# Kernel optimization log

Measured on AMD Instinct MI355X. Metric: run time of the kernel, lower is better.

Reference implementation:

```python
import jax
import jax.numpy as jnp
from jax import lax
import numpy as np

D_MODEL = 2048
BATCH = 4
SEQ = 4096
DEPTH = 2
DEC_BATCH = 8
DEC_SEQ = 16
PAST_LEN = 1024

CHUNK = 64
Q_BLOCK = 128
D_MIX = D_MODEL
D_A = D_MIX // 2
H_A = 4
DV_A = D_A // H_A
DK_A = DV_A // 2
D_B = D_MIX - D_A
H_B = 8
DH_B = D_B // H_B
D_FF = 4 * D_MODEL
N_GATES = 2 * H_A + H_B
ALPHA = (2 * DEPTH) ** 0.25
BETA = (8 * DEPTH) ** -0.25
LN_EPS = 1e-5
HEAD_NORM_EPS = 1e-6
IN_WIDTHS = (H_A * DK_A, H_A * DK_A, D_A, D_A, H_A, H_A, D_B, D_B, D_B, H_B)
N_IN = sum(IN_WIDTHS)
SPLIT_POINTS = tuple(int(s) for s in np.cumsum(IN_WIDTHS)[:-1])


def layer_norm(x, g, b):
    xf = x.astype(jnp.float32)
    mu = jnp.mean(xf, axis=-1, keepdims=True)
    var = jnp.mean(jnp.square(xf - mu), axis=-1, keepdims=True)
    y = (xf - mu) * lax.rsqrt(var + LN_EPS) * g.astype(jnp.float32) + b.astype(jnp.float32)
    return y.astype(x.dtype)


def heads_first(t, n_heads):
    b, l, _ = t.shape
    return t.reshape(b, l, n_heads, -1).transpose(0, 2, 1, 3).astype(jnp.float32)


def mlstm_chunk(carry, inp):
    c, n, m = carry
    q, k, v, ig, lf = inp
    cl = q.shape[2]
    b = jnp.cumsum(lf, axis=-1)
    causal = jnp.tril(jnp.ones((cl, cl), dtype=bool))
    d = jnp.where(causal, b[..., :, None] - b[..., None, :] + ig[..., None, :], -jnp.inf)
    g = b + m[..., None]
    m_t = jnp.maximum(g, jnp.max(d, axis=-1))
    w_inter = jnp.exp(g - m_t)
    s = jnp.einsum('bhtk,bhsk->bhts', q, k) * jnp.exp(d - m_t[..., None])
    num = w_inter[..., None] * jnp.einsum('bhvk,bhtk->bhtv', c, q) + jnp.einsum('bhts,bhsv->bhtv', s, v)
    den = w_inter * jnp.einsum('bhk,bhtk->bht', n, q) + jnp.sum(s, axis=-1)
    h = num / jnp.maximum(jnp.abs(den), jnp.exp(-m_t))[..., None]
    m_new = m_t[..., -1]
    a = jnp.exp(b[..., -1:] - b + ig - m_new[..., None])
    decay = jnp.exp(b[..., -1] + m - m_new)
    c_new = decay[..., None, None] * c + jnp.einsum('bhs,bhsv,bhsk->bhvk', a, v, k)
    n_new = decay[..., None] * n + jnp.einsum('bhs,bhsk->bhk', a, k)
    return (c_new, n_new, m_new), h


def mlstm_sequence(q, k, v, ig, lf, c0, n0, m0):
    bsz, nh, l, _ = q.shape
    cl = min(CHUNK, l)
    nc = l // cl

    def to_chunks(t):
        return jnp.moveaxis(t.reshape(t.shape[:2] + (nc, cl) + t.shape[3:]), 2, 0)

    carry0 = (c0.astype(jnp.float32), n0.astype(jnp.float32), m0.astype(jnp.float32))
    xs = (to_chunks(q), to_chunks(k), to_chunks(v), to_chunks(ig), to_chunks(lf))
    (c, n, m), h = lax.scan(mlstm_chunk, carry0, xs)
    h = jnp.moveaxis(h, 0, 2).reshape(bsz, nh, l, -1)
    return h, c, n, m


def mlstm_mixer(qa, ka, va, oa, ig, lf, g_head, c0, n0, m0):
    bsz, l, _ = qa.shape
    q = heads_first(qa, H_A) * (DK_A ** -0.5)
    k = heads_first(ka, H_A)
    v = heads_first(va, H_A)
    h, c, n, m = mlstm_sequence(q, k, v, ig.transpose(0, 2, 1), lf.transpose(0, 2, 1), c0, n0, m0)
    h = h * lax.rsqrt(jnp.mean(jnp.square(h), axis=-1, keepdims=True) + HEAD_NORM_EPS)
    h = h.transpose(0, 2, 1, 3).reshape(bsz, l, D_A) * g_head.astype(jnp.float32)
    h = h * jax.nn.sigmoid(oa.astype(jnp.float32))
    return h.astype(qa.dtype), c, n, m


def fox_attend(q, fq, pos_q, k, v, fk):
    logits = jnp.einsum('bthd,bshd->bhts', q, k, preferred_element_type=jnp.float32) * (DH_B ** -0.5)
    logits = logits + fq.transpose(0, 2, 1)[..., :, None] - fk.transpose(0, 2, 1)[..., None, :]
    visible = jnp.arange(k.shape[1])[None, :] <= pos_q[:, None]
    p = jax.nn.softmax(jnp.where(visible, logits, -jnp.inf), axis=-1)
    return jnp.einsum('bhts,bshd->bthd', p.astype(v.dtype), v)


def fox_prompt(q, k, v, lf):
    bsz, l, nh, dh = q.shape
    f = jnp.cumsum(lf, axis=1)

    def block(i):
        start = i * Q_BLOCK
        qb = lax.dynamic_slice_in_dim(q, start, Q_BLOCK, axis=1)
        fb = lax.dynamic_slice_in_dim(f, start, Q_BLOCK, axis=1)
        return fox_attend(qb, fb, start + jnp.arange(Q_BLOCK), k, v, f)

    out = lax.map(block, jnp.arange(l // Q_BLOCK))
    return jnp.moveaxis(out, 0, 1).reshape(bsz, l, nh * dh)


def fox_sample(q, k, v, lf, ck, cv, clf):
    bsz, l, nh, dh = q.shape
    past = ck.shape[1]
    k_all = jnp.concatenate([ck.astype(k.dtype), k], axis=1)
    v_all = jnp.concatenate([cv.astype(v.dtype), v], axis=1)
    f = jnp.cumsum(jnp.concatenate([clf.astype(jnp.float32), lf], axis=1), axis=1)
    out = fox_attend(q, f[:, past:], past + jnp.arange(l), k_all, v_all, f)
    return out.reshape(bsz, l, nh * dh)


def trunk_layer(x, past, w_in, b_gates, g_mlstm, w_out, ln1_g, ln1_b, w_up, w_down, ln2_g, ln2_b):
    bsz, l, _ = x.shape
    qa, ka, va, oa, ia, fa, qb, kb, vb, fb = jnp.split(x @ w_in, SPLIT_POINTS, axis=-1)
    gates = jnp.concatenate([ia, fa, fb], axis=-1).astype(jnp.float32) + b_gates.astype(jnp.float32)
    ig = gates[..., :H_A]
    lfa = jax.nn.log_sigmoid(gates[..., H_A:2 * H_A])
    lfb = jax.nn.log_sigmoid(gates[..., 2 * H_A:])
    qb = qb.reshape(bsz, l, H_B, DH_B)
    kb = kb.reshape(bsz, l, H_B, DH_B)
    vb = vb.reshape(bsz, l, H_B, DH_B)
    if past is None:
        c0 = jnp.zeros((bsz, H_A, DV_A, DK_A), jnp.float32)
        n0 = jnp.zeros((bsz, H_A, DK_A), jnp.float32)
        m0 = jnp.zeros((bsz, H_A), jnp.float32)
        h_b = fox_prompt(qb, kb, vb, lfb)
    else:
        ck, cv, clf, c0, n0, m0 = past
        h_b = fox_sample(qb, kb, vb, lfb, ck, cv, clf)
    h_a, c, n, m = mlstm_mixer(qa, ka, va, oa, ig, lfa, g_mlstm, c0, n0, m0)
    mix = jnp.concatenate([h_a, h_b.astype(h_a.dtype)], axis=-1) @ w_out
    x1 = layer_norm(ALPHA * x + mix, ln1_g, ln1_b)
    ff = jnp.square(jax.nn.relu(x1 @ w_up)) @ w_down
    y = layer_norm(ALPHA * x1 + ff, ln2_g, ln2_b)
    dt = x.dtype
    return y, (kb, vb, lfb.astype(dt), c.astype(dt), n.astype(dt), m.astype(dt))


def stack_field(states, i):
    return jnp.stack([s[i] for s in states], axis=0)


def setup_inputs(seed: int = 0) -> dict:
    key = jax.random.key(seed)
    ks = jax.random.split(key, 20)
    nrm = jax.random.normal
    f32 = jnp.float32
    x_prompt = nrm(ks[0], (BATCH, SEQ, D_MODEL), f32)
    x_sample = nrm(ks[1], (DEC_BATCH, DEC_SEQ, D_MODEL), f32)
    cache_fox_k = nrm(ks[2], (DEPTH, DEC_BATCH, PAST_LEN, H_B, DH_B), f32)
    cache_fox_v = nrm(ks[3], (DEPTH, DEC_BATCH, PAST_LEN, H_B, DH_B), f32)
    cache_fox_logf = jax.nn.log_sigmoid(3.0 + nrm(ks[4], (DEPTH, DEC_BATCH, PAST_LEN, H_B), f32))
    state_mlstm_c = 0.1 * nrm(ks[5], (DEPTH, DEC_BATCH, H_A, DV_A, DK_A), f32)
    state_mlstm_n = 0.1 * nrm(ks[6], (DEPTH, DEC_BATCH, H_A, DK_A), f32)
    state_mlstm_m = 1.0 + 0.5 * nrm(ks[7], (DEPTH, DEC_BATCH, H_A), f32)
    w_in = nrm(ks[8], (DEPTH, D_MODEL, N_IN), f32) * (D_MODEL ** -0.5)
    gate_base = jnp.concatenate([jnp.full((H_A,), -1.0, f32),
                                 jnp.linspace(3.0, 6.0, H_A, dtype=f32),
                                 jnp.linspace(1.0, 5.0, H_B, dtype=f32)])
    b_gates = gate_base[None, :] + 0.1 * nrm(ks[9], (DEPTH, N_GATES), f32)
    g_mlstm = 1.0 + 0.01 * nrm(ks[10], (DEPTH, D_A), f32)
    w_out = nrm(ks[11], (DEPTH, D_MIX, D_MODEL), f32) * (D_MIX ** -0.5 * BETA)
    ln1_g = 1.0 + 0.01 * nrm(ks[12], (DEPTH, D_MODEL), f32)
    ln1_b = 0.01 * nrm(ks[13], (DEPTH, D_MODEL), f32)
    w_up = nrm(ks[14], (DEPTH, D_MODEL, D_FF), f32) * (D_MODEL ** -0.5)
    w_down = nrm(ks[15], (DEPTH, D_FF, D_MODEL), f32) * (D_FF ** -0.5 * BETA)
    ln2_g = 1.0 + 0.01 * nrm(ks[16], (DEPTH, D_MODEL), f32)
    ln2_b = 0.01 * nrm(ks[17], (DEPTH, D_MODEL), f32)
    return {'x_prompt': x_prompt, 'x_sample': x_sample,
            'cache_fox_k': cache_fox_k, 'cache_fox_v': cache_fox_v, 'cache_fox_logf': cache_fox_logf,
            'state_mlstm_c': state_mlstm_c, 'state_mlstm_n': state_mlstm_n, 'state_mlstm_m': state_mlstm_m,
            'w_in': w_in, 'b_gates': b_gates, 'g_mlstm': g_mlstm, 'w_out': w_out,
            'ln1_g': ln1_g, 'ln1_b': ln1_b, 'w_up': w_up, 'w_down': w_down,
            'ln2_g': ln2_g, 'ln2_b': ln2_b}


def reference(x_prompt, x_sample, cache_fox_k, cache_fox_v, cache_fox_logf, state_mlstm_c,
              state_mlstm_n, state_mlstm_m, w_in, b_gates, g_mlstm, w_out, ln1_g, ln1_b,
              w_up, w_down, ln2_g, ln2_b):
    yp = x_prompt
    ys = x_sample
    new_p = []
    new_s = []
    for layer in range(DEPTH):
        weights = (w_in[layer], b_gates[layer], g_mlstm[layer], w_out[layer], ln1_g[layer],
                   ln1_b[layer], w_up[layer], w_down[layer], ln2_g[layer], ln2_b[layer])
        yp, st_p = trunk_layer(yp, None, *weights)
        past = (cache_fox_k[layer], cache_fox_v[layer], cache_fox_logf[layer],
                state_mlstm_c[layer], state_mlstm_n[layer], state_mlstm_m[layer])
        ys, st_s = trunk_layer(ys, past, *weights)
        new_p.append(st_p)
        new_s.append(st_s)
    fox_k_p = stack_field(new_p, 0)
    fox_v_p = stack_field(new_p, 1)
    fox_logf_p = stack_field(new_p, 2)
    mlstm_c_p = stack_field(new_p, 3)
    mlstm_n_p = stack_field(new_p, 4)
    mlstm_m_p = stack_field(new_p, 5)
    fox_k_s = stack_field(new_s, 0)
    fox_v_s = stack_field(new_s, 1)
    fox_logf_s = stack_field(new_s, 2)
    mlstm_c_s = stack_field(new_s, 3)
    mlstm_n_s = stack_field(new_s, 4)
    mlstm_m_s = stack_field(new_s, 5)
    return (yp, ys, fox_k_p, fox_v_p, fox_logf_p, mlstm_c_p, mlstm_n_p, mlstm_m_p,
            fox_k_s, fox_v_s, fox_logf_s, mlstm_c_s, mlstm_n_s, mlstm_m_s)
```

## Files before the change

### kernel.hip

```cpp
#include <hip/hip_runtime.h>
#include <hip/hip_cooperative_groups.h>
#include <cstdio>
#include <cstdint>
namespace cg = cooperative_groups;

constexpr int DM = 2048, NBATCH = 4, SEQ = 4096, MP = NBATCH * SEQ;
constexpr int SBATCH = 8, SLEN = 16, MS = SBATCH * SLEN;
constexpr int MT = MP + MS, MPAD = 16640;
constexpr int PAST = 1024, HA = 4, DVA = 256, DKA = 128, HB = 8, DHB = 128, DFF = 8192;
constexpr int NP = 6144;
constexpr int NIN = 6400, NINSRC = 6160;
constexpr int PC_QA = 0, PC_KA = 512, PC_VA = 1024, PC_OA = 2048, PC_QB = 3072, PC_KB = 4096, PC_VB = 5120;
constexpr float ALPHA = 1.4142135623730951f;
constexpr float LN_EPS = 1e-5f, HN_EPS = 1e-6f;
constexpr float LOG2E = 1.4426950408889634f;
constexpr float QA_SCALE = 0.08838834764831845f;
constexpr float QB_SCALE = 0.08838834764831845f * 1.4426950408889634f;

constexpr size_t O_YP = 0, O_YS = O_YP + (size_t)MP * DM, O_KP = O_YS + (size_t)MS * DM, O_VP = O_KP + (size_t)2 * MP * 1024,
                 O_LFP = O_VP + (size_t)2 * MP * 1024, O_CP = O_LFP + (size_t)2 * MP * 8, O_NP = O_CP + (size_t)2 * 4 * 4 * 256 * 128,
                 O_MP = O_NP + (size_t)2 * 4 * 4 * 128, O_KS = O_MP + 32, O_VS = O_KS + (size_t)2 * MS * 1024, O_LFS = O_VS + (size_t)2 * MS * 1024,
                 O_CS = O_LFS + (size_t)2 * MS * 8, O_NS = O_CS + (size_t)2 * 8 * 4 * 256 * 128, O_MS = O_NS + (size_t)2 * 8 * 4 * 128, O_END = O_MS + 64;

constexpr size_t MiB = 1u << 20;
// ... 245 lines not shown
#pragma unroll
        for (int ai = 0; ai < 2; ++ai)
#pragma unroll
            for (int m = 0; m < 4; ++m) { const size_t off = (size_t)(row0 + ai * 128 + m * 16) * DM + col0;
#pragma unroll
                for (int bj = 0; bj < 2; ++bj) { const u32x4 r = *(const GAS u32x4*)(R + off + bj * 128);
                    f32x4 v0 = acc[ai][bj][m][0], v1 = acc[ai][bj][m][1];
                    v0[0] += ALPHA * bflo(r.x); v0[1] += ALPHA * bfhi(r.x); v0[2] += ALPHA * bflo(r.y); v0[3] += ALPHA * bfhi(r.y);
                    v1[0] += ALPHA * bflo(r.z); v1[1] += ALPHA * bfhi(r.z); v1[2] += ALPHA * bflo(r.w); v1[3] += ALPHA * bfhi(r.w);
                    u32x4 w; w.x = pkbf(v0[0], v0[1]); w.y = pkbf(v0[2], v0[3]); w.z = pkbf(v1[0], v1[1]); w.w = pkbf(v1[2], v1[3]);
                    *(GAS u32x4*)(Z + off + bj * 128) = w; } }
    }
};
struct EpiPart {
    static constexpr bool PERM = true, AFTER_DRAIN = false;
    float* part;
    __device__ __forceinline__ void operator()(const f32x4 (&acc)[2][2][4][2], const pg8::Unit& u, int wr, int wc, int fr, int fq) const {
        const int r0 = wr * 64 + fr, col0 = u.pn * 256 + wc * 32 + 8 * fq;
#pragma unroll
        for (int m = 0; m < 4; ++m) { float* dst = part + ((size_t)u.pk * MS + r0 + m * 16) * DM + col0;
#pragma unroll
            for (int bj = 0; bj < 2; ++bj) { *(GAS f32x4*)(dst + bj * 128) = acc[0][bj][m][0]; *(GAS f32x4*)(dst + bj * 128 + 4) = acc[0][bj][m][1]; } }
    }
};
struct EpiUp {
    static constexpr bool PERM = true, AFTER_DRAIN = false;
    bf16_t* H;
    __device__ __forceinline__ void operator()(const f32x4 (&acc)[2][2][4][2], const pg8::Unit& u, int wr, int wc, int fr, int fq) const {
        const int row0 = u.pm * 256 + wr * 64 + fr, col0 = u.pn * 256 + wc * 32 + 8 * fq;
#pragma unroll
        for (int ai = 0; ai < 2; ++ai)
#pragma unroll
            for (int m = 0; m < 4; ++m) { const size_t off = (size_t)(row0 + ai * 128 + m * 16) * DFF + col0;
#pragma unroll
                for (int bj = 0; bj < 2; ++bj) { f32x4 v0 = acc[ai][bj][m][0], v1 = acc[ai][bj][m][1];
#pragma unroll
                    for (int i = 0; i < 4; ++i) { const float a = fmaxf(v0[i], 0.f), b = fmaxf(v1[i], 0.f); v0[i] = a * a; v1[i] = b * b; }
                    u32x4 w; w.x = pkbf(v0[0], v0[1]); w.y = pkbf(v0[2], v0[3]); w.z = pkbf(v1[0], v1[1]); w.w = pkbf(v1[2], v1[3]);
                    *(GAS u32x4*)(H + off + bj * 128) = w; } }
    }
};

#define LDS_WAIT() asm volatile("s_waitcnt lgkmcnt(0)" ::: "memory")
__device__ __forceinline__ float scan_sum64(float x, int lane) {
#pragma unroll
    for (int o = 1; o < 64; o <<= 1) { const float y = __shfl_up(x, o); if (lane >= o) x += y; }
    return x;
}
__device__ __forceinline__ float scan_max64(float x, int lane) {
#pragma unroll
    for (int o = 1; o < 64; o <<= 1) { const float y = __shfl_up(x, o); if (lane >= o) x = fmaxf(x, y); }
    return x;
}
__device__ __forceinline__ float wave_sum64(float v) {
#pragma unroll
    for (int o = 1; o < 64; o <<= 1) v += __shfl_xor(v, o);
    return v;
}

__device__ __forceinline__ float xsum32(float x) { auto rr = __builtin_amdgcn_permlane32_swap(__float_as_uint(x), __float_as_uint(x), false, false); return __uint_as_float(rr[0]) + __uint_as_float(rr[1]); }
__device__ __forceinline__ float xmax32(float x) { auto rr = __builtin_amdgcn_permlane32_swap(__float_as_uint(x), __float_as_uint(x), false, false); return fmaxf(__uint_as_float(rr[0]), __uint_as_float(rr[1])); }
__device__ __forceinline__ float dpp_f(float x, const int ctrl_sel) {
    const int v = __float_as_int(x); int r;
    if (ctrl_sel == 0) r = __builtin_amdgcn_update_dpp(v, v, 0xB1, 0xF, 0xF, false);
    else if (ctrl_sel == 1) r = __builtin_amdgcn_update_dpp(v, v, 0x4E, 0xF, 0xF, false);
    else r = __builtin_amdgcn_update_dpp(v, v, 0x141, 0xF, 0xF, false);
    return __int_as_float(r);
}
__device__ __forceinline__ float bperm_f(int srclane, float x) { return __int_as_float(__builtin_amdgcn_ds_bpermute(srclane << 2, __float_as_int(x))); }
__device__ __forceinline__ float scan_sum64l(float x, int lane) {
#pragma unroll
    for (int o = 1; o < 64; o <<= 1) { const float y = bperm_f(lane - o, x); if (lane >= o) x += y; }
    return x;
}
__device__ __forceinline__ float scan_max64l(float x, int lane) {
#pragma unroll
    for (int o = 1; o < 64; o <<= 1) { const float y = bperm_f(lane - o, x); if (lane >= o) x = fmaxf(x, y); }
    return x;
}
__device__ __forceinline__ f32x16 mfma32(bf16x8 a, bf16x8 b, f32x16 c) { return __builtin_amdgcn_mfma_f32_32x32x16_bf16(a, b, c, 0, 0, 0); }
__device__ __forceinline__ f32x4 mfma16(bf16x8 a, bf16x8 b, f32x4 c) { return __builtin_amdgcn_mfma_f32_16x16x32_bf16(a, b, c, 0, 0, 0); }
__device__ __forceinline__ float fexp2(float x) { return __builtin_amdgcn_exp2f(x); }

struct Args { const float* in[18]; float* out; unsigned char* ws; int ph_lo, ph_hi; };
struct TItem { const float* W; bf16_t* WT; int Nsrc, K, nblk, r; bool inmap; };
__device__ __forceinline__ TItem ti_decode(const Args& a, int layer, int it) {
    unsigned char* ws = as_global(a.ws);
    constexpr int I_IN = 32 * 200, I_OUT = 32 * 64, I_UP = 32 * 256;
    TItem t; int r = it;
    if (r < I_IN) { t.W = as_global(a.in[8]) + (size_t)layer * DM * NINSRC; t.WT = (bf16_t*)(ws + WS_WIN); t.Nsrc = NINSRC; t.K = DM; t.nblk = 200; t.r = r; t.inmap = true; return t; } r -= I_IN;
    if (r < I_OUT) { t.W = as_global(a.in[11]) + (size_t)layer * DM * DM; t.WT = (bf16_t*)(ws + (layer ? WS_WOUT2 : WS_WOUT)); t.Nsrc = DM; t.K = DM; t.nblk = 64; t.r = r; t.inmap = false; return t; } r -= I_OUT;
    if (r < I_UP) { t.W = as_global(a.in[14]) + (size_t)layer * DM * DFF; t.WT = (bf16_t*)(ws + (layer ? WS_WUP2 : WS_WUP)); t.Nsrc = DFF; t.K = DM; t.nblk = 256; t.r = r; t.inmap = false; return t; } r -= I_UP;
    t.W = as_global(a.in[15]) + (size_t)layer * DFF * DM; t.WT = (bf16_t*)(ws + WS_WDN); t.Nsrc = DM; t.K = DFF; t.nblk = 64; t.r = r; t.inmap = false; return t;
}
__device__ __forceinline__ int ti_srccol(const TItem& t, int lane) { const int nd = 32 * (t.r % t.nblk) + (lane & 31);
    return t.inmap ? (nd < 3072 ? nd : (nd < 6144 ? nd + 8 : (nd < 6152 ? nd - 3072 : (nd < 6160 ? nd : -1)))) : nd; }
__device__ __forceinline__ void ti_load(const TItem& t, int lane, float (&v)[32]) {
    const int k0 = 64 * (t.r / t.nblk), sc = ti_srccol(t, lane);
    const GAS float* wp = (const GAS float*)t.W + (size_t)(k0 + (lane >> 5)) * t.Nsrc + (sc >= 0 ? sc : 0);
#pragma unroll
    for (int i = 0; i < 32; ++i) v[i] = wp[(size_t)(2 * i) * t.Nsrc];
}
__device__ __forceinline__ void ti_finish(const TItem& t, int lane, LAS float* scr, const float (&v)[32]) {
    const int k0 = 64 * (t.r / t.nblk), n0 = 32 * (t.r % t.nblk), sc = ti_srccol(t, lane);
#pragma unroll
    for (int i = 0; i < 32; ++i) scr[(2 * i + (lane >> 5)) * 33 + (lane & 31)] = sc >= 0 ? v[i] : 0.f;
    LDS_WAIT();
    const int c = lane & 7;
#pragma unroll
    for (int j = 0; j < 4; ++j) { const int n = (lane >> 3) + 8 * j; const LAS float* s = scr + (8 * c) * 33 + n;
        u32x4 o; o.x = pkbf(s[0 * 33], s[1 * 33]); o.y = pkbf(s[2 * 33], s[3 * 33]); o.z = pkbf(s[4 * 33], s[5 * 33]); o.w = pkbf(s[6 * 33], s[7 * 33]);
        *(GAS u32x4*)(t.WT + (size_t)(n0 + n) * t.K + k0 + 8 * c) = o; }
    LDS_WAIT();
}
__device__ __forceinline__ void convert_weights(const Args& a, int layer, LAS float* scr, int gw, int NGW, int lane, int it_end = 1 << 30) {
    constexpr int I_ALL = 32 * 200 + 32 * 64 + 32 * 256 + 128 * 64;
    const int it_stop = it_end < I_ALL ? it_end : I_ALL;
    if (gw >= it_stop) return;
    float va[32], vb[32];
    TItem cur = ti_decode(a, layer, gw); ti_load(cur, lane, va);
    for (int it = gw; it < it_stop; it += NGW) {
        const bool more = it + NGW < it_stop; TItem nxt = cur;
        if (more) { nxt = ti_decode(a, layer, it + NGW); ti_load(nxt, lane, vb); }
        ti_finish(cur, lane, scr, va);
        if (more) {
#pragma unroll
            for (int i = 0; i < 32; ++i) va[i] = vb[i]; }
        cur = nxt;
    }
}
__device__ __forceinline__ void convert_x(const Args& a, int gw, int NGW, int lane) {
    bf16_t* XB = (bf16_t*)(as_global(a.ws) + WS_XB);
    f32x4 xr[8];
#define CX_LOAD(row_) do { const GAS f32x4* x_ = (const GAS f32x4*)((row_) < MP ? as_global(a.in[0]) + (size_t)(row_) * DM : as_global(a.in[1]) + (size_t)((row_) - MP) * DM) + lane; _Pragma("unroll") for (int j = 0; j < 8; ++j) xr[j] = x_[64 * j]; } while (0)
    if (gw < MT) CX_LOAD(gw);
    for (int row = gw; row < MPAD; row += NGW) {
        GAS u32x2* o = (GAS u32x2*)(XB + (size_t)row * DM) + lane;
        if (row < MT) { u32x2 w[8];
#pragma unroll
            for (int j = 0; j < 8; ++j) { w[j].x = pkbf(xr[j][0], xr[j][1]); w[j].y = pkbf(xr[j][2], xr[j][3]); }
            if (row + NGW < MT) CX_LOAD(row + NGW);
#pragma unroll
            for (int j = 0; j < 8; ++j) o[64 * j] = w[j]; }
        else {
#pragma unroll
            for (int j = 0; j < 8; ++j) o[64 * j] = (u32x2){0u, 0u}; }
    }
#undef CX_LOAD
}
__device__ __forceinline__ void ln_phase(const bf16_t* Z, const bf16_t* RES, const float* part, int nsl, const float* g, const float* b, bf16_t* XB, float* outp, float* outs, int gw, int NGW, int lane) {
    f32x4 gv[8], bv[8];
#pragma unroll
    for (int j = 0; j < 8; ++j) { gv[j] = ((const GAS f32x4*)g)[lane + 64 * j]; bv[j] = ((const GAS f32x4*)b)[lane + 64 * j]; }
    u32x2 zr[8];
#define LN_LOAD(row_) do { const GAS u32x2* z_ = (const GAS u32x2*)(((row_) < MP ? Z : RES) + (size_t)(row_) * DM) + lane; _Pragma("unroll") for (int j = 0; j < 8; ++j) zr[j] = z_[64 * j]; } while (0)
    if (gw < MT) LN_LOAD(gw);
    for (int row = gw; row < MT; row += NGW) {
        f32x4 v[8]; float s = 0.f;
        const float sc = row < MP ? 1.0f : ALPHA;
#pragma unroll
        for (int j = 0; j < 8; ++j) v[j] = (f32x4){sc * bflo(zr[j].x), sc * bfhi(zr[j].x), sc * bflo(zr[j].y), sc * bfhi(zr[j].y)};
        if (row + NGW < MT) LN_LOAD(row + NGW);
        if (row >= MP) {
            for (int sl = 0; sl < nsl; ++sl) { const GAS f32x4* p = (const GAS f32x4*)(part + ((size_t)sl * MS + (row - MP)) * DM) + lane;
#pragma unroll
                for (int j = 0; j < 8; ++j) v[j] += p[64 * j]; } }
#pragma unroll
        for (int j = 0; j < 8; ++j) s += (v[j][0] + v[j][1]) + (v[j][2] + v[j][3]);
        const float mean = wave_sum64(s) * (1.f / DM); float s2 = 0.f;
#pragma unroll
        for (int j = 0; j < 8; ++j) { v[j] = v[j] - mean; s2 += (v[j][0] * v[j][0] + v[j][1] * v[j][1]) + (v[j][2] * v[j][2] + v[j][3] * v[j][3]); }
        const float rstd = 1.0f / sqrtf(wave_sum64(s2) * (1.f / DM) + LN_EPS);
#pragma unroll
        for (int j = 0; j < 8; ++j) v[j] = v[j] * rstd * gv[j] + bv[j];
        if (XB) { GAS u32x2* o = (GAS u32x2*)(XB + (size_t)row * DM) + lane;
#pragma unroll
            for (int j = 0; j < 8; ++j) { u32x2 w; w.x = pkbf(v[j][0], v[j][1]); w.y = pkbf(v[j][2], v[j][3]); o[64 * j] = w; } }
        if (outp) { GAS f32x4* o = (GAS f32x4*)(row < MP ? outp + (size_t)row * DM : outs + (size_t)(row - MP) * DM) + lane;
#pragma unroll
            for (int j = 0; j < 8; ++j) o[64 * j] = v[j]; }
    }
#undef LN_LOAD
}

constexpr int AT_K = 0, AT_V = 34816, AT_NF = 75776, AT_SCR = 92160, AVP = 320;
__device__ __forceinline__ void fox_prompt_unit(LAS char* L, const bf16_t* P, const float* lfT, bf16_t* MIX, int b, int h, int qb, const int wv) {
    const int tid = opaque_tid(wv), lane = tid & 63, wid = __builtin_amdgcn_readfirstlane(tid >> 6), r32 = lane & 31, hi = lane >> 5, i16 = lane & 15, cb = (lane >> 4) & 1;
    const int qend = 256 * (qb + 1), NT = 4 * (qb + 1);
    const size_t rowb = (size_t)b * SEQ;
    LAS float* nfk = (LAS float*)(L + AT_NF); LAS float* scr = (LAS float*)(L + AT_SCR);
    {
        float v[8]; const bool act = 8 * tid < qend;
        if (act) { const GAS f32x4* src = (const GAS f32x4*)(lfT + (size_t)(b * 8 + h) * 4096 + 8 * tid); const f32x4 a = src[0], c = src[1];
            v[0] = a[0]; v[1] = a[1]; v[2] = a[2]; v[3] = a[3]; v[4] = c[0]; v[5] = c[1]; v[6] = c[2]; v[7] = c[3]; }
        else {
#pragma unroll
            for (int i = 0; i < 8; ++i) v[i] = 0.f; }
#pragma unroll
        for (int i = 1; i < 8; ++i) v[i] += v[i - 1];
        const float tot = v[7]; const float x = scan_sum64(tot, lane);
        if (lane == 63) scr[wid] = x;
        __syncthreads();
        float off = 0.f;
        for (int w = 0; w < wid; ++w) off += scr[w];
        const float base = off + x - tot;
        if (act) {
#pragma unroll
            for (int i = 0; i < 8; ++i) nfk[8 * tid + i] = -(base + v[i]) * LOG2E; }
    }
    const bf16_t* Kg = P + rowb * NP + PC_KB + h * 128; const bf16_t* Vg = P + rowb * NP + PC_VB + h * 128;
    u32x4 kr[2], vr[2];
#define AT_LOAD(t) do { _Pragma("unroll") for (int i_ = 0; i_ < 2; ++i_) { const int c_ = tid + 512 * i_, row_ = c_ >> 4, ch_ = c_ & 15; \
        kr[i_] = *(const GAS u32x4*)(Kg + (size_t)(64 * (t) + row_) * NP + ch_ * 8); vr[i_] = *(const GAS u32x4*)(Vg + (size_t)(64 * (t) + row_) * NP + ch_ * 8); } } while (0)
#define AT_STORE(buf) do { _Pragma("unroll") for (int i_ = 0; i_ < 2; ++i_) { const int c_ = tid + 512 * i_, row_ = c_ >> 4, ch_ = c_ & 15; \
        *(LAS u32x4*)(L + AT_K + (buf) * 17408 + row_ * 272 + ch_ * 16) = kr[i_]; *(LAS u32x4*)(L + AT_V + (buf) * 20480 + row_ * AVP + ch_ * 16) = vr[i_]; } } while (0)
    bf16x8 qf[8];
    { const bf16_t* Qg = P + (rowb + 256 * qb + 32 * wid + r32) * NP + PC_QB + h * 128 + 8 * hi;
#pragma unroll
        for (int kk = 0; kk < 8; ++kk) qf[kk] = *(const GAS bf16x8*)(Qg + 16 * kk); }
    f32x16 o[4];
#pragma unroll
    for (int d = 0; d < 4; ++d)
#pragma unroll
        for (int r = 0; r < 16; ++r) o[d][r] = 0.f;
    float m = -INFINITY, l = 0.f;
    AT_LOAD(0); AT_STORE(0);
    __syncthreads();
    for (int t = 0; t < NT; ++t) {
        if (t + 1 < NT) AT_LOAD(t + 1);
        const int jb = t - (NT - 4);
        if (!(jb >= 0 && 64 * jb > 32 * wid + 31)) {
            LAS const char* Kb = L + AT_K + (t & 1) * 17408; LAS const char* Vb = L + AT_V + (t & 1) * 20480;
            LAS const float* nf = nfk + 64 * t;
            f32x16 s0, s1;
#pragma unroll
            for (int g = 0; g < 4; ++g) { const f32x4 a = *(LAS const f32x4*)(nf + 8 * g + 4 * hi), c = *(LAS const f32x4*)(nf + 32 + 8 * g + 4 * hi);
                s0[4 * g] = a[0]; s0[4 * g + 1] = a[1]; s0[4 * g + 2] = a[2]; s0[4 * g + 3] = a[3]; s1[4 * g] = c[0]; s1[4 * g + 1] = c[1]; s1[4 * g + 2] = c[2]; s1[4 * g + 3] = c[3]; }
            {
                bf16x8 ka[16];
#pragma unroll
                for (int kk = 0; kk < 8; ++kk) { ka[2 * kk] = *(LAS const bf16x8*)(Kb + r32 * 272 + kk * 32 + hi * 16); ka[2 * kk + 1] = *(LAS const bf16x8*)(Kb + (32 + r32) * 272 + kk * 32 + hi * 16); }
                __builtin_amdgcn_sched_barrier(0);
#pragma unroll
                for (int kk = 0; kk < 8; ++kk) { s0 = mfma32(ka[2 * kk], qf[kk], s0); s1 = mfma32(ka[2 * kk + 1], qf[kk], s1); }
                __builtin_amdgcn_sched_barrier(0);
            }
            if (jb >= 0 && 64 * jb + 63 > 32 * wid) { const int q = 32 * wid + r32;
#pragma unroll
                for (int r = 0; r < 16; ++r) { const int kv = 64 * jb + crow(r, hi); if (kv > q) s0[r] = -INFINITY; if (kv + 32 > q) s1[r] = -INFINITY; } }
            float mx = fmaxf(s0[0], s1[0]);
#pragma unroll
            for (int r = 1; r < 16; ++r) mx = fmaxf(mx, fmaxf(s0[r], s1[r]));
            mx = xmax32(mx);
            const float mn = fmaxf(m, mx), alpha = fexp2(m - mn); m = mn;
            float ls = 0.f;
#pragma unroll
            for (int r = 0; r < 16; ++r) { s0[r] = fexp2(s0[r] - mn); s1[r] = fexp2(s1[r] - mn); ls += s0[r] + s1[r]; }
            l = l * alpha + ls;
#pragma unroll
            for (int d = 0; d < 4; ++d)
#pragma unroll
                for (int r = 0; r < 16; ++r) o[d][r] *= alpha;
            bf16x8 pf[4];
            { u32x4 w;
              w.x = pkbf(s0[0], s0[1]); w.y = pkbf(s0[2], s0[3]); w.z = pkbf(s0[4], s0[5]); w.w = pkbf(s0[6], s0[7]); pf[0] = __builtin_bit_cast(bf16x8, w);
// ... 543 lines not shown
#define PHON(k) ((PH_MASK >> (k)) & 1)
__global__ void __launch_bounds__(512) fwd_megakernel(Args args) {
    extern __shared__ __attribute__((aligned(16))) unsigned char lds_raw[];
    LAS unsigned char* lds = (LAS unsigned char*)lds_raw;
    cg::grid_group grid = cg::this_grid();
    const int wv = __builtin_amdgcn_readfirstlane((int)threadIdx.x >> 6);
    volatile LAS unsigned* xst = (volatile LAS unsigned*)(lds + LDS_BYTES - 32);
    if (threadIdx.x < 2) xst[threadIdx.x] = 0u;
    __syncthreads();
    const XcdBarrier xbar = xcd_barrier_post((unsigned*)as_global(args.ws) + 4096, xst);
    if (args.ph_lo < 0) grid.sync();
#define GRID_SYNC() xcd_barrier(xbar)
    const int G = gridDim.x, NGW = G * 8, wave = wv, gw = blockIdx.x * 8 + wave;
#define KT_LANE() (opaque_tid(wv) & 63)
#ifndef REP_SUB
#define REP_SUB -1
#define REP_N 0
#endif
    for (int ph = args.ph_lo; ph < args.ph_hi; ++ph) {
      const int nrep = (REP_SUB >= 0 && ph > 0 && (ph - 1) % 7 == REP_SUB) ? 1 + REP_N : 1;
      for (int rep = 0; rep < nrep; ++rep) {
        unsigned char* ws = args.ws; float* out = args.out; asm volatile("" : "+s"(ws), "+s"(out)); ws = as_global(ws); out = as_global(out);
    bf16_t* XB = (bf16_t*)(ws + WS_XB); bf16_t* Pb = (bf16_t*)(ws + WS_P); bf16_t* MIX = (bf16_t*)(ws + WS_MIX); bf16_t* Hb = (bf16_t*)(ws + WS_H);
    float* Gt = (float*)(ws + WS_G); float* lfT = (float*)(ws + WS_LFT); float* lfS = (float*)(ws + WS_LFS); bf16_t* Z = (bf16_t*)(ws + WS_Z);
    unsigned* ctl = (unsigned*)(ws + WS_CTL); float* PART = (float*)(ws + WS_PART);
        const int wave = wv, gw = blockIdx.x * 8 + wave;
#define KT_LANE() (opaque_tid(wv) & 63)
        if (ph == 0) { if (PHON(0)) {
            convert_x(args, gw, NGW, KT_LANE());
            convert_weights(args, 0, (LAS float*)(lds + wave * 16384), gw, NGW, KT_LANE()); }
        } else {
            const int layer = (ph - 1) / 7, sub = (ph - 1) % 7;
            if (sub == 0) { if (PHON(1)) {
                pg8::Gemm g{XB, (const bf16_t*)(ws + WS_WIN), MPAD, NIN, DM, DM}; pg8::StaticOrder S; S.init(MPAD, NIN, G, (int)blockIdx.x);
                EpiIn E{Pb, Gt, lfT, lfS, as_global(args.in[9]) + layer * 16, out + O_KP + (size_t)layer * MP * 1024, out + O_VP + (size_t)layer * MP * 1024,
                        out + O_KS + (size_t)layer * MS * 1024, out + O_VS + (size_t)layer * MS * 1024, out + O_LFP + (size_t)layer * MP * 8, out + O_LFS + (size_t)layer * MS * 8};
                pg8::gemm_phase<EpiIn, pg8::StaticOrder, true, true>(lds, g, S, E, wv); }
            } else if (sub == 1) {
                LAS int* slot = (LAS int*)(lds + LDS_BYTES - 64);
                bf16_t* UC = (bf16_t*)Z; float* GS = (float*)((unsigned char*)Z + 64 * MiB); float* NL = GS + 1024 * 128; float* NSV = NL + 1024 * 128; float* MSV = NSV + 1024 * 128;
#ifndef REP_STAGE
#define REP_STAGE 0
#endif
                for (int r2 = 0; r2 < (REP_STAGE == 1 ? 2 : 1); ++r2) { if (r2) GRID_SYNC();
                for (;;) {
                    __syncthreads();
                    if (opaque_tid(wv) == 0) slot[0] = (int)atomicAdd(ctl + 64 * (1 + layer + 2 * r2), 1u);
                    __syncthreads();
                    const int it = slot[0];
                    if (it >= 1632 + (layer == 0 ? NCONV_ITEMS : 0)) break;
                    if (it >= 1632) { if (PHON(9)) { const int c0i = (it - 1632) * 16;
                        convert_weights(args, 1, (LAS float*)(lds + wave * 16384), c0i + wave, 8, KT_LANE(), c0i + 16); }
                        continue; }
                    if (it >= 608) { if (PHON(2)) { const int ci = it - 608, chain = ci >> 6, j = ci & 63;
                        mlstm_passA((LAS char*)lds, Pb, Gt, UC, GS, NL, ci, (size_t)(chain >> 2) * SEQ + 64 * j, chain & 3, wv); }
                    } else if (it >= 64 && it < 96) { if (PHON(2)) { const int sb = (it - 64) >> 2, hh = (it - 64) & 3; const size_t si = (size_t)(layer * 8 + sb) * 4 + hh;
                        mlstm_item((LAS char*)lds, Pb, Gt, MIX, as_global(args.in[10]) + layer * 1024, (size_t)MP + sb * 16, hh, 1, 16, as_global(args.in[5]) + si * 32768, as_global(args.in[6]) + si * 128, as_global(args.in[7]) + si,
                                   out + O_CS + si * 32768, out + O_NS + si * 128, out + O_MS + si, wv); }
                    } else if (it < 64) { if (PHON(3)) { const int sb = it >> 3, h = it & 7;
                        fox_sample_item((LAS char*)lds, Pb, lfS, as_global(args.in[2]) + (size_t)layer * SBATCH * PAST * 1024, as_global(args.in[3]) + (size_t)layer * SBATCH * PAST * 1024,
                                        as_global(args.in[4]) + (size_t)layer * SBATCH * PAST * 8, MIX, sb, h, wv); }
                    } else if (PHON(4)) { const int qb = 15 - ((it - 96) >> 5), bh = (it - 96) & 31;
                        fox_prompt_unit((LAS char*)lds, Pb, lfT, MIX, bh >> 3, bh & 7, qb, wv); }
                } }
                GRID_SYNC();
                for (int r2 = 0; r2 < (REP_STAGE == 2 ? 2 : 1); ++r2) { if (r2) GRID_SYNC();
                if (PHON(2)) mlstm_passB(UC, GS, NL, NSV, MSV, out + O_CP + (size_t)layer * 16 * 32768, out + O_NP + (size_t)layer * 16 * 128, out + O_MP + layer * 16,
                                        (int)blockIdx.x * 512 + opaque_tid(wv), G * 512); }
                GRID_SYNC();
                for (int r2 = 0; r2 < (REP_STAGE == 3 ? 2 : 1); ++r2) { if (r2) GRID_SYNC();
                for (int it = (int)blockIdx.x; it < 1024; it += G) {
                    __syncthreads();
                    if (PHON(2)) { const int ci = it, chain = ci >> 6, j = ci & 63;
                        mlstm_passC((LAS char*)lds, Pb, Gt, UC, GS, NSV, MSV, MIX, as_global(args.in[10]) + layer * 1024, ci, j, (size_t)(chain >> 2) * SEQ + 64 * j, chain & 3, wv); }
                } }
            } else if (sub == 2) { if (PHON(5)) {
                { pg8::Gemm g{MIX, (const bf16_t*)(ws + (layer ? WS_WOUT2 : WS_WOUT)), MP, DM, DM, DM}; pg8::StaticOrder S; S.init(MP, DM, G, (int)blockIdx.x);
                  EpiRes E{XB, Z};
                  pg8::gemm_phase<EpiRes, pg8::StaticOrder, true, true>(lds, g, S, E, wv); }
                { pg8::Gemm g{MIX, (const bf16_t*)(ws + (layer ? WS_WOUT2 : WS_WOUT)), MPAD, DM, DM / NSL_OUT, DM}; pg8::SplitOrder S; S.init(DM, NSL_OUT, MP / 256, G, (int)blockIdx.x);
                  EpiPart E{PART};
                  pg8::gemm_phase<EpiPart, pg8::SplitOrder, true, true>(lds, g, S, E, wv); } }
            } else if (sub == 3) {
                if (PHON(6)) ln_phase(Z, XB, PART, NSL_OUT, as_global(args.in[12]) + layer * DM, as_global(args.in[13]) + layer * DM, XB, nullptr, nullptr, gw, NGW, KT_LANE());
            } else if (sub == 4) { if (PHON(7)) {
                pg8::Gemm g{XB, (const bf16_t*)(ws + (layer ? WS_WUP2 : WS_WUP)), MPAD, DFF, DM, DM}; pg8::StaticOrder S; S.init(MPAD, DFF, G, (int)blockIdx.x);
                EpiUp E{Hb};
                pg8::gemm_phase<EpiUp, pg8::StaticOrder, true, true>(lds, g, S, E, wv); }
            } else if (sub == 5) { if (PHON(8)) {
                { pg8::Gemm g{Hb, (const bf16_t*)(ws + WS_WDN), MP, DM, DFF, DFF}; pg8::StaticOrder S; S.init(MP, DM, G, (int)blockIdx.x);
                  EpiRes E{XB, Z};
                  pg8::gemm_phase<EpiRes, pg8::StaticOrder, true, true>(lds, g, S, E, wv); }
                { pg8::Gemm g{Hb, (const bf16_t*)(ws + WS_WDN), MPAD, DM, DFF / NSL_DN, DFF}; pg8::SplitOrder S; S.init(DM, NSL_DN, MP / 256, G, (int)blockIdx.x);
                  EpiPart E{PART};
                  pg8::gemm_phase<EpiPart, pg8::SplitOrder, true, true>(lds, g, S, E, wv); } }
            } else if (PHON(9)) {
                if (layer == 0) { ln_phase(Z, XB, PART, NSL_DN, as_global(args.in[16]), as_global(args.in[17]), XB, nullptr, nullptr, gw, NGW, KT_LANE());
                    convert_weights(args, 1, (LAS float*)(lds + wave * 16384), NCONV_EARLY + gw, NGW, KT_LANE()); }
                else ln_phase(Z, XB, PART, NSL_DN, as_global(args.in[16]) + DM, as_global(args.in[17]) + DM, nullptr, out + O_YP, out + O_YS, gw, NGW, KT_LANE());
            }
        }
        if (rep + 1 < nrep) GRID_SYNC();
      }
        if (ph + 1 < args.ph_hi) GRID_SYNC();
    }
}

extern "C" void kernel_launch(void* const* d_in, const int* in_sizes, int n_in, void* d_out, int out_size, void* d_ws, size_t ws_size, hipStream_t stream) {
    static int grid = 0;
    if (grid == 0) {
        if (n_in != 18 || (size_t)out_size != O_END || ws_size < WS_END) { fprintf(stderr, "kernel_launch: unexpected shapes (n_in %d out %d ws %zu)\n", n_in, out_size, ws_size); grid = -1; return; }
        int dev = 0, cus = 0, per_cu = 0;
        hipGetDevice(&dev); hipDeviceGetAttribute(&cus, hipDeviceAttributeMultiprocessorCount, dev);
        hipFuncSetAttribute((const void*)fwd_megakernel, hipFuncAttributeMaxDynamicSharedMemorySize, LDS_BYTES);
        hipOccupancyMaxActiveBlocksPerMultiprocessor(&per_cu, (const void*)fwd_megakernel, 512, LDS_BYTES);
        (void)hipGetLastError();
        if (per_cu < 1) per_cu = 1;
        grid = cus;
        if (grid > cus * per_cu) grid = cus * per_cu;
    }
    if (grid < 0) return;
    hipMemsetAsync((char*)d_ws + WS_CTL, 0, 65536, stream);
    Args a{};
    for (int i = 0; i < 18; ++i) a.in[i] = (const float*)d_in[i];
    a.out = (float*)d_out; a.ws = (unsigned char*)d_ws; a.ph_lo = 0; a.ph_hi = NPHASE;
    void* kargs[] = {&a};
    hipError_t e = hipLaunchCooperativeKernel((const void*)fwd_megakernel, dim3(grid), dim3(512), kargs, LDS_BYTES, stream);
    if (e != hipSuccess) fprintf(stderr, "cooperative launch failed: %s (grid %d)\n", hipGetErrorString(e), grid);
}
```

Measured before the change: 4.059 ms.

## Split sample-row LayerNorm partial reduction across block waves, simplify weight transpose loop

```diff
diff --git a/kernel.hip b/kernel.hip
--- a/kernel.hip
+++ b/kernel.hip
@@ -351,51 +351,38 @@
 __device__ __forceinline__ f32x4 mfma16(bf16x8 a, bf16x8 b, f32x4 c) { return __builtin_amdgcn_mfma_f32_16x16x32_bf16(a, b, c, 0, 0, 0); }
 __device__ __forceinline__ float fexp2(float x) { return __builtin_amdgcn_exp2f(x); }
 
-struct Args { const float* in[18]; float* out; unsigned char* ws; int ph_lo, ph_hi; };
-struct TItem { const float* W; bf16_t* WT; int Nsrc, K, nblk, r; bool inmap; };
-__device__ __forceinline__ TItem ti_decode(const Args& a, int layer, int it) {
-    unsigned char* ws = as_global(a.ws);
-    constexpr int I_IN = 32 * 200, I_OUT = 32 * 64, I_UP = 32 * 256;
-    TItem t; int r = it;
-    if (r < I_IN) { t.W = as_global(a.in[8]) + (size_t)layer * DM * NINSRC; t.WT = (bf16_t*)(ws + WS_WIN); t.Nsrc = NINSRC; t.K = DM; t.nblk = 200; t.r = r; t.inmap = true; return t; } r -= I_IN;
-    if (r < I_OUT) { t.W = as_global(a.in[11]) + (size_t)layer * DM * DM; t.WT = (bf16_t*)(ws + (layer ? WS_WOUT2 : WS_WOUT)); t.Nsrc = DM; t.K = DM; t.nblk = 64; t.r = r; t.inmap = false; return t; } r -= I_OUT;
-    if (r < I_UP) { t.W = as_global(a.in[14]) + (size_t)layer * DM * DFF; t.WT = (bf16_t*)(ws + (layer ? WS_WUP2 : WS_WUP)); t.Nsrc = DFF; t.K = DM; t.nblk = 256; t.r = r; t.inmap = false; return t; } r -= I_UP;
-    t.W = as_global(a.in[15]) + (size_t)layer * DFF * DM; t.WT = (bf16_t*)(ws + WS_WDN); t.Nsrc = DM; t.K = DFF; t.nblk = 64; t.r = r; t.inmap = false; return t;
-}
-__device__ __forceinline__ int ti_srccol(const TItem& t, int lane) { const int nd = 32 * (t.r % t.nblk) + (lane & 31);
-    return t.inmap ? (nd < 3072 ? nd : (nd < 6144 ? nd + 8 : (nd < 6152 ? nd - 3072 : (nd < 6160 ? nd : -1)))) : nd; }
-__device__ __forceinline__ void ti_load(const TItem& t, int lane, float (&v)[32]) {
-    const int k0 = 64 * (t.r / t.nblk), sc = ti_srccol(t, lane);
-    const GAS float* wp = (const GAS float*)t.W + (size_t)(k0 + (lane >> 5)) * t.Nsrc + (sc >= 0 ? sc : 0);
-#pragma unroll
-    for (int i = 0; i < 32; ++i) v[i] = wp[(size_t)(2 * i) * t.Nsrc];
-}
-__device__ __forceinline__ void ti_finish(const TItem& t, int lane, LAS float* scr, const float (&v)[32]) {
-    const int k0 = 64 * (t.r / t.nblk), n0 = 32 * (t.r % t.nblk), sc = ti_srccol(t, lane);
-#pragma unroll
-    for (int i = 0; i < 32; ++i) scr[(2 * i + (lane >> 5)) * 33 + (lane & 31)] = sc >= 0 ? v[i] : 0.f;
+__device__ __forceinline__ void transpose_item(const float* W, int Nsrc, int K, bf16_t* WT, LAS float* scr, int item, int nblk, int lane, bool inmap) {
+    const int kb = item / nblk, nb = item % nblk, k0 = 64 * kb, n0 = 32 * nb;
+    const int nd = n0 + (lane & 31); int sc = nd;
+    if (inmap) sc = nd < 3072 ? nd : (nd < 6144 ? nd + 8 : (nd < 6152 ? nd - 3072 : (nd < 6160 ? nd : -1)));
+    float wv_[32];
+    const GAS float* wp = (const GAS float*)W + (size_t)(k0 + (lane >> 5)) * Nsrc + (sc >= 0 ? sc : 0);
+#pragma unroll
+    for (int i = 0; i < 32; ++i) wv_[i] = wp[(size_t)(2 * i) * Nsrc];
+#pragma unroll
+    for (int i = 0; i < 32; ++i) scr[(2 * i + (lane >> 5)) * 33 + (lane & 31)] = sc >= 0 ? wv_[i] : 0.f;
     LDS_WAIT();
     const int c = lane & 7;
 #pragma unroll
     for (int j = 0; j < 4; ++j) { const int n = (lane >> 3) + 8 * j; const LAS float* s = scr + (8 * c) * 33 + n;
         u32x4 o; o.x = pkbf(s[0 * 33], s[1 * 33]); o.y = pkbf(s[2 * 33], s[3 * 33]); o.z = pkbf(s[4 * 33], s[5 * 33]); o.w = pkbf(s[6 * 33], s[7 * 33]);
-        *(GAS u32x4*)(t.WT + (size_t)(n0 + n) * t.K + k0 + 8 * c) = o; }
+        *(GAS u32x4*)(WT + (size_t)(n0 + n) * K + k0 + 8 * c) = o; }
     LDS_WAIT();
 }
+struct Args { const float* in[18]; float* out; unsigned char* ws; int ph_lo, ph_hi; };
+
 __device__ __forceinline__ void convert_weights(const Args& a, int layer, LAS float* scr, int gw, int NGW, int lane, int it_end = 1 << 30) {
-    constexpr int I_ALL = 32 * 200 + 32 * 64 + 32 * 256 + 128 * 64;
-    const int it_stop = it_end < I_ALL ? it_end : I_ALL;
-    if (gw >= it_stop) return;
-    float va[32], vb[32];
-    TItem cur = ti_decode(a, layer, gw); ti_load(cur, lane, va);
+    unsigned char* ws = as_global(a.ws);
+    const float* w_in = as_global(a.in[8]) + (size_t)layer * DM * NINSRC; const float* w_out = as_global(a.in[11]) + (size_t)layer * DM * DM;
+    const float* w_up = as_global(a.in[14]) + (size_t)layer * DM * DFF; const float* w_dn = as_global(a.in[15]) + (size_t)layer * DFF * DM;
+    constexpr int I_IN = 32 * 200, I_OUT = 32 * 64, I_UP = 32 * 256, I_DN = 128 * 64;
+    const int it_stop = it_end < I_IN + I_OUT + I_UP + I_DN ? it_end : I_IN + I_OUT + I_UP + I_DN;
     for (int it = gw; it < it_stop; it += NGW) {
-        const bool more = it + NGW < it_stop; TItem nxt = cur;
-        if (more) { nxt = ti_decode(a, layer, it + NGW); ti_load(nxt, lane, vb); }
-        ti_finish(cur, lane, scr, va);
-        if (more) {
-#pragma unroll
-            for (int i = 0; i < 32; ++i) va[i] = vb[i]; }
-        cur = nxt;
+        int r = it;
+        if (r < I_IN) { transpose_item(w_in, NINSRC, DM, (bf16_t*)(ws + WS_WIN), scr, r, 200, lane, true); continue; } r -= I_IN;
+        if (r < I_OUT) { transpose_item(w_out, DM, DM, (bf16_t*)(ws + (layer ? WS_WOUT2 : WS_WOUT)), scr, r, 64, lane, false); continue; } r -= I_OUT;
+        if (r < I_UP) { transpose_item(w_up, DFF, DM, (bf16_t*)(ws + (layer ? WS_WUP2 : WS_WUP)), scr, r, 256, lane, false); continue; } r -= I_UP;
+        transpose_item(w_dn, DM, DFF, (bf16_t*)(ws + WS_WDN), scr, r, 64, lane, false);
     }
 }
 __device__ __forceinline__ void convert_x(const Args& a, int gw, int NGW, int lane) {
@@ -417,39 +404,53 @@
     }
 #undef CX_LOAD
 }
-__device__ __forceinline__ void ln_phase(const bf16_t* Z, const bf16_t* RES, const float* part, int nsl, const float* g, const float* b, bf16_t* XB, float* outp, float* outs, int gw, int NGW, int lane) {
+__device__ __forceinline__ void ln_phase(const bf16_t* Z, const bf16_t* RES, const float* part, int nsl, const float* g, const float* b, bf16_t* XB, float* outp, float* outs, int gw, int NGW, int lane,
+                                         LAS float* scr, int wave, int bid, int nblk) {
     f32x4 gv[8], bv[8];
 #pragma unroll
     for (int j = 0; j < 8; ++j) { gv[j] = ((const GAS f32x4*)g)[lane + 64 * j]; bv[j] = ((const GAS f32x4*)b)[lane + 64 * j]; }
+#define LN_FINISH(v, row) do { float s = 0.f; \
+        _Pragma("unroll") for (int j = 0; j < 8; ++j) s += (v[j][0] + v[j][1]) + (v[j][2] + v[j][3]); \
+        const float mean = wave_sum64(s) * (1.f / DM); float s2 = 0.f; \
+        _Pragma("unroll") for (int j = 0; j < 8; ++j) { v[j] = v[j] - mean; s2 += (v[j][0] * v[j][0] + v[j][1] * v[j][1]) + (v[j][2] * v[j][2] + v[j][3] * v[j][3]); } \
+        const float rstd = 1.0f / sqrtf(wave_sum64(s2) * (1.f / DM) + LN_EPS); \
+        _Pragma("unroll") for (int j = 0; j < 8; ++j) v[j] = v[j] * rstd * gv[j] + bv[j]; \
+        if (XB) { GAS u32x2* o = (GAS u32x2*)(XB + (size_t)(row) * DM) + lane; \
+            _Pragma("unroll") for (int j = 0; j < 8; ++j) { u32x2 w; w.x = pkbf(v[j][0], v[j][1]); w.y = pkbf(v[j][2], v[j][3]); o[64 * j] = w; } } \
+        if (outp) { GAS f32x4* o = (GAS f32x4*)((row) < MP ? outp + (size_t)(row) * DM : outs + (size_t)((row) - MP) * DM) + lane; \
+            _Pragma("unroll") for (int j = 0; j < 8; ++j) o[64 * j] = v[j]; } } while (0)
+    for (int r = bid; r < MS; r += nblk) {
+        f32x4 acc[8];
+#pragma unroll
+        for (int j = 0; j < 8; ++j) acc[j] = (f32x4){0.f, 0.f, 0.f, 0.f};
+        for (int sl = wave; sl < nsl; sl += 8) { const GAS f32x4* p = (const GAS f32x4*)(part + ((size_t)sl * MS + r) * DM) + lane;
+#pragma unroll
+            for (int j = 0; j < 8; ++j) acc[j] += p[64 * j]; }
+#pragma unroll
+        for (int j = 0; j < 8; ++j) *(LAS f32x4*)(scr + wave * 2048 + (lane + 64 * j) * 4) = acc[j];
+        __syncthreads();
+        if (wave == 0) { const GAS u32x2* z_ = (const GAS u32x2*)(RES + (size_t)(MP + r) * DM) + lane; f32x4 v[8];
+#pragma unroll
+            for (int j = 0; j < 8; ++j) { const u32x2 w = z_[64 * j]; v[j] = (f32x4){ALPHA * bflo(w.x), ALPHA * bfhi(w.x), ALPHA * bflo(w.y), ALPHA * bfhi(w.y)}; }
+#pragma unroll
+            for (int w8 = 0; w8 < 8; ++w8)
+#pragma unroll
+                for (int j = 0; j < 8; ++j) v[j] += *(LAS const f32x4*)(scr + w8 * 2048 + (lane + 64 * j) * 4);
+            LN_FINISH(v, MP + r); }
+        __syncthreads();
+    }
     u32x2 zr[8];
-#define LN_LOAD(row_) do { const GAS u32x2* z_ = (const GAS u32x2*)(((row_) < MP ? Z : RES) + (size_t)(row_) * DM) + lane; _Pragma("unroll") for (int j = 0; j < 8; ++j) zr[j] = z_[64 * j]; } while (0)
-    if (gw < MT) LN_LOAD(gw);
-    for (int row = gw; row < MT; row += NGW) {
-        f32x4 v[8]; float s = 0.f;
-        const float sc = row < MP ? 1.0f : ALPHA;
-#pragma unroll
-        for (int j = 0; j < 8; ++j) v[j] = (f32x4){sc * bflo(zr[j].x), sc * bfhi(zr[j].x), sc * bflo(zr[j].y), sc * bfhi(zr[j].y)};
-        if (row + NGW < MT) LN_LOAD(row + NGW);
-        if (row >= MP) {
-            for (int sl = 0; sl < nsl; ++sl) { const GAS f32x4* p = (const GAS f32x4*)(part + ((size_t)sl * MS + (row - MP)) * DM) + lane;
-#pragma unroll
-                for (int j = 0; j < 8; ++j) v[j] += p[64 * j]; } }
-#pragma unroll
-        for (int j = 0; j < 8; ++j) s += (v[j][0] + v[j][1]) + (v[j][2] + v[j][3]);
-        const float mean = wave_sum64(s) * (1.f / DM); float s2 = 0.f;
-#pragma unroll
-        for (int j = 0; j < 8; ++j) { v[j] = v[j] - mean; s2 += (v[j][0] * v[j][0] + v[j][1] * v[j][1]) + (v[j][2] * v[j][2] + v[j][3] * v[j][3]); }
-        const float rstd = 1.0f / sqrtf(wave_sum64(s2) * (1.f / DM) + LN_EPS);
-#pragma unroll
-        for (int j = 0; j < 8; ++j) v[j] = v[j] * rstd * gv[j] + bv[j];
-        if (XB) { GAS u32x2* o = (GAS u32x2*)(XB + (size_t)row * DM) + lane;
-#pragma unroll
-            for (int j = 0; j < 8; ++j) { u32x2 w; w.x = pkbf(v[j][0], v[j][1]); w.y = pkbf(v[j][2], v[j][3]); o[64 * j] = w; } }
-        if (outp) { GAS f32x4* o = (GAS f32x4*)(row < MP ? outp + (size_t)row * DM : outs + (size_t)(row - MP) * DM) + lane;
-#pragma unroll
-            for (int j = 0; j < 8; ++j) o[64 * j] = v[j]; }
+#define LN_LOAD(row_) do { const GAS u32x2* z_ = (const GAS u32x2*)(Z + (size_t)(row_) * DM) + lane; _Pragma("unroll") for (int j = 0; j < 8; ++j) zr[j] = z_[64 * j]; } while (0)
+    if (gw < MP) LN_LOAD(gw);
+    for (int row = gw; row < MP; row += NGW) {
+        f32x4 v[8];
+#pragma unroll
+        for (int j = 0; j < 8; ++j) v[j] = (f32x4){bflo(zr[j].x), bfhi(zr[j].x), bflo(zr[j].y), bfhi(zr[j].y)};
+        if (row + NGW < MP) LN_LOAD(row + NGW);
+        LN_FINISH(v, row);
     }
 #undef LN_LOAD
+#undef LN_FINISH
 }
 
 constexpr int AT_K = 0, AT_V = 34816, AT_NF = 75776, AT_SCR = 92160, AVP = 320;
@@ -1159,7 +1160,7 @@
                   EpiPart E{PART};
                   pg8::gemm_phase<EpiPart, pg8::SplitOrder, true, true>(lds, g, S, E, wv); } }
             } else if (sub == 3) {
-                if (PHON(6)) ln_phase(Z, XB, PART, NSL_OUT, as_global(args.in[12]) + layer * DM, as_global(args.in[13]) + layer * DM, XB, nullptr, nullptr, gw, NGW, KT_LANE());
+                if (PHON(6)) ln_phase(Z, XB, PART, NSL_OUT, as_global(args.in[12]) + layer * DM, as_global(args.in[13]) + layer * DM, XB, nullptr, nullptr, gw, NGW, KT_LANE(), (LAS float*)lds, wave, (int)blockIdx.x, G);
             } else if (sub == 4) { if (PHON(7)) {
                 pg8::Gemm g{XB, (const bf16_t*)(ws + (layer ? WS_WUP2 : WS_WUP)), MPAD, DFF, DM, DM}; pg8::StaticOrder S; S.init(MPAD, DFF, G, (int)blockIdx.x);
                 EpiUp E{Hb};
@@ -1172,9 +1173,9 @@
                   EpiPart E{PART};
                   pg8::gemm_phase<EpiPart, pg8::SplitOrder, true, true>(lds, g, S, E, wv); } }
             } else if (PHON(9)) {
-                if (layer == 0) { ln_phase(Z, XB, PART, NSL_DN, as_global(args.in[16]), as_global(args.in[17]), XB, nullptr, nullptr, gw, NGW, KT_LANE());
+                if (layer == 0) { ln_phase(Z, XB, PART, NSL_DN, as_global(args.in[16]), as_global(args.in[17]), XB, nullptr, nullptr, gw, NGW, KT_LANE(), (LAS float*)lds, wave, (int)blockIdx.x, G);
                     convert_weights(args, 1, (LAS float*)(lds + wave * 16384), NCONV_EARLY + gw, NGW, KT_LANE()); }
-                else ln_phase(Z, XB, PART, NSL_DN, as_global(args.in[16]) + DM, as_global(args.in[17]) + DM, nullptr, out + O_YP, out + O_YS, gw, NGW, KT_LANE());
+                else ln_phase(Z, XB, PART, NSL_DN, as_global(args.in[16]) + DM, as_global(args.in[17]) + DM, nullptr, out + O_YP, out + O_YS, gw, NGW, KT_LANE(), (LAS float*)lds, wave, (int)blockIdx.x, G);
             }
         }
         if (rep + 1 < nrep) GRID_SYNC();
```

Result: no change. 4.019 ms (-1.0%).
